# Optimization experiments

Hardware: AMD Instinct MI355X
Metric: run time of the kernel (lower is better)

## Reference

```python
"""Hybrid chunk-causal streaming encoder trunk, DEPTH layers, final RMSNorm.

Input  x: (BATCH, SEQ, D_MODEL) float32.  Output: (BATCH, SEQ, D_MODEL).
Even layers: parallel head groups of multi-head latent attention (MLA, low-rank
q / kv compression + decoupled rotary key, block-causal chunk mask) and
stick-breaking attention (no softmax, no positions, strictly causal), sharing one
combined input projection and one output projection (outputs concatenated).
Odd layers: chunked band attention (own chunk + 8 previous chunks) with a learned
per-head bias indexed by clipped relative distance.
Every layer: pre-RMSNorm -> mixer -> residual add, pre-RMSNorm -> SwiGLU -> residual add.
"""
import functools
import jax, jax.numpy as jnp
from jax import lax

D_MODEL = 1024
BATCH = 8
SEQ = 2048
DEPTH = 2

CHUNK = 64
Q_BLOCK = 128
MLA_HEADS = 8
MLA_NOPE = 64
MLA_ROPE = 32
MLA_V = 64
Q_LORA = 384
KV_LORA = 256
ROPE_THETA = 10000.0
SB_HEADS = 8
SB_DIM = 64
C_HEADS = 16
C_DIM = 64
LEFT_CHUNKS = 8
BAND = (LEFT_CHUNKS + 1) * CHUNK
REL_CLIP = 256
D_FF = -(-8 * D_MODEL // (3 * 256)) * 256
EVEN_IN = Q_LORA + KV_LORA + MLA_ROPE + 3 * SB_HEADS * SB_DIM
MIX_EVEN = MLA_HEADS * MLA_V + SB_HEADS * SB_DIM
MIX_ODD = C_HEADS * C_DIM
N_EVEN = (DEPTH + 1) // 2
N_ODD = DEPTH // 2
RMS_EPS = 1e-6


def rms_norm(x, g):
    x32 = x.astype(jnp.float32)
    y = x32 * lax.rsqrt(jnp.mean(x32 * x32, axis=-1, keepdims=True) + RMS_EPS)
    return (y * g.astype(jnp.float32)).astype(x.dtype)


def rope_tables(seq, dim):
    pos = jnp.arange(seq, dtype=jnp.float32)
    inv_freq = ROPE_THETA ** (-jnp.arange(0, dim, 2, dtype=jnp.float32) / dim)
    ang = pos[:, None] * inv_freq[None, :]
    return jnp.cos(ang), jnp.sin(ang)


def apply_rope(x, cos, sin):
    half = x.shape[-1] // 2
    c, s = cos.astype(x.dtype), sin.astype(x.dtype)
    x1, x2 = x[..., :half], x[..., half:]
    return jnp.concatenate([x1 * c - x2 * s, x2 * c + x1 * s], axis=-1)


def swiglu(u, w_gate, w_up, w_down):
    return (jax.nn.silu(u @ w_gate) * (u @ w_up)) @ w_down


def mla_stick_breaking_mixer(u, w_in, g_cq, w_uq, g_ckv, w_ukv, w_out):
    """Parallel head groups: MLA (8 heads) | stick-breaking (8 heads). u: (B,S,D)."""
    bsz, seq, _ = u.shape
    proj = u @ w_in
    o1 = Q_LORA
    o2 = o1 + KV_LORA
    o3 = o2 + MLA_ROPE
    nb = SB_HEADS * SB_DIM
    c_q, c_kv, k_r = proj[..., :o1], proj[..., o1:o2], proj[..., o2:o3]
    q_b = proj[..., o3:o3 + nb].reshape(bsz, seq, SB_HEADS, SB_DIM)
    k_b = proj[..., o3 + nb:o3 + 2 * nb].reshape(bsz, seq, SB_HEADS, SB_DIM)
    v_b = proj[..., o3 + 2 * nb:].reshape(bsz, seq, SB_HEADS, SB_DIM)

    cos, sin = rope_tables(seq, MLA_ROPE)
    q_a = (rms_norm(c_q, g_cq) @ w_uq).reshape(bsz, seq, MLA_HEADS, MLA_NOPE + MLA_ROPE)
    q_a = jnp.concatenate([q_a[..., :MLA_NOPE],
                           apply_rope(q_a[..., MLA_NOPE:], cos[:, None, :], sin[:, None, :])], axis=-1)
    kv = (rms_norm(c_kv, g_ckv) @ w_ukv).reshape(bsz, seq, MLA_HEADS, MLA_NOPE + MLA_V)
    k_rope = apply_rope(k_r, cos, sin)
    k_a = jnp.concatenate([kv[..., :MLA_NOPE],
                           jnp.broadcast_to(k_rope[:, :, None, :], (bsz, seq, MLA_HEADS, MLA_ROPE))], axis=-1)
    v_a = kv[..., MLA_NOPE:]
    scale_a = (MLA_NOPE + MLA_ROPE) ** -0.5
    scale_b = SB_DIM ** -0.5

    outs_a, outs_b = [], []
    for blk in range(seq // Q_BLOCK):
        t0 = blk * Q_BLOCK
        kend = t0 + Q_BLOCK
        t_pos = t0 + jnp.arange(Q_BLOCK)[:, None]
        s_pos = jnp.arange(kend)[None, :]
        s_a = jnp.einsum('bqhd,bkhd->bhqk', q_a[:, t0:kend], k_a[:, :kend]).astype(jnp.float32) * scale_a
        chunk_ok = (s_pos // CHUNK) <= (t_pos // CHUNK)
        p_a = jax.nn.softmax(jnp.where(chunk_ok, s_a, -jnp.inf), axis=-1)
        outs_a.append(jnp.einsum('bhqk,bkhd->bqhd', p_a.astype(v_a.dtype), v_a[:, :kend]))
        z = jnp.einsum('bqhd,bkhd->bhqk', q_b[:, t0:kend], k_b[:, :kend]).astype(jnp.float32) * scale_b
        before = s_pos < t_pos
        log_keep = jnp.where(before, jax.nn.log_sigmoid(-z), 0.0)
        log_between = lax.cumsum(log_keep, axis=3, reverse=True) - log_keep
        w_b = jnp.where(before, jnp.exp(jax.nn.log_sigmoid(z) + log_between), 0.0)
        outs_b.append(jnp.einsum('bhqk,bkhd->bqhd', w_b.astype(v_b.dtype), v_b[:, :kend]))

    o_a = jnp.concatenate(outs_a, axis=1).reshape(bsz, seq, MLA_HEADS * MLA_V)
    o_b = jnp.concatenate(outs_b, axis=1).reshape(bsz, seq, SB_HEADS * SB_DIM)
    return jnp.concatenate([o_a, o_b], axis=-1) @ w_out


def chunk_band_mixer(u, w_qkv, rel_bias, w_out):
    """Each chunk attends to itself and the previous LEFT_CHUNKS chunks. u: (B,S,D)."""
    bsz, seq, _ = u.shape
    n_chunks = seq // CHUNK
    qkv = (u @ w_qkv).reshape(bsz, n_chunks, CHUNK, 3, C_HEADS, C_DIM)
    q, k, v = qkv[:, :, :, 0], qkv[:, :, :, 1], qkv[:, :, :, 2]
    pad = ((0, 0), (LEFT_CHUNKS, 0), (0, 0), (0, 0), (0, 0))
    k_p = jnp.pad(k, pad)
    v_p = jnp.pad(v, pad)
    scores = jnp.concatenate(
        [jnp.einsum('bnqhd,bnkhd->bnhqk', q, k_p[:, i:i + n_chunks]) for i in range(LEFT_CHUNKS + 1)],
        axis=-1).astype(jnp.float32) * (C_DIM ** -0.5)
    q_in = jnp.arange(CHUNK)[:, None]
    j = jnp.arange(BAND)[None, :]
    rel = (LEFT_CHUNKS - j // CHUNK) * CHUNK + q_in - j % CHUNK
    bias = rel_bias[:, jnp.clip(rel, -REL_CLIP, REL_CLIP) + REL_CLIP]
    valid = (jnp.arange(n_chunks)[:, None] - LEFT_CHUNKS + j // CHUNK) >= 0
    scores = scores + bias.astype(jnp.float32)[None, None]
    p = jax.nn.softmax(jnp.where(valid[None, :, None, None, :], scores, -jnp.inf), axis=-1).astype(v.dtype)
    parts = [jnp.einsum('bnhqk,bnkhd->bnqhd', p[..., i * CHUNK:(i + 1) * CHUNK], v_p[:, i:i + n_chunks])
             for i in range(LEFT_CHUNKS + 1)]
    o = functools.reduce(jnp.add, parts)
    return o.reshape(bsz, seq, MIX_ODD) @ w_out


def setup_inputs(seed: int = 0) -> dict:
    key = jax.random.key(seed)
    ks = jax.random.split(key, 17)
    f32 = jnp.float32

    def nrm(k, shape, fan_in):
        return jax.random.normal(k, shape, f32) * (fan_in ** -0.5)

    def gain(k, shape):
        return 1.0 + 0.05 * jax.random.normal(k, shape, f32)

    return {
        "x": jax.random.normal(ks[0], (BATCH, SEQ, D_MODEL), f32),
        "ev_w_in": nrm(ks[1], (N_EVEN, D_MODEL, EVEN_IN), D_MODEL),
        "ev_g_cq": gain(ks[2], (N_EVEN, Q_LORA)),
        "ev_w_uq": nrm(ks[3], (N_EVEN, Q_LORA, MLA_HEADS * (MLA_NOPE + MLA_ROPE)), Q_LORA),
        "ev_g_ckv": gain(ks[4], (N_EVEN, KV_LORA)),
        "ev_w_ukv": nrm(ks[5], (N_EVEN, KV_LORA, MLA_HEADS * (MLA_NOPE + MLA_V)), KV_LORA),
        "ev_w_out": nrm(ks[6], (N_EVEN, MIX_EVEN, D_MODEL), MIX_EVEN),
        "od_w_qkv": nrm(ks[7], (N_ODD, D_MODEL, 3 * MIX_ODD), D_MODEL),
        "od_rel_bias": 0.1 * jax.random.normal(ks[8], (N_ODD, C_HEADS, 2 * REL_CLIP + 1), f32),
        "od_w_out": nrm(ks[9], (N_ODD, MIX_ODD, D_MODEL), MIX_ODD),
        "g_mix": gain(ks[10], (DEPTH, D_MODEL)),
        "g_ffn": gain(ks[11], (DEPTH, D_MODEL)),
        "w_gate": nrm(ks[12], (DEPTH, D_MODEL, D_FF), D_MODEL),
        "w_up": nrm(ks[13], (DEPTH, D_MODEL, D_FF), D_MODEL),
        "w_down": nrm(ks[14], (DEPTH, D_FF, D_MODEL), D_FF),
        "g_final": gain(ks[15], (D_MODEL,)),
    }


def reference(x, ev_w_in, ev_g_cq, ev_w_uq, ev_g_ckv, ev_w_ukv, ev_w_out,
              od_w_qkv, od_rel_bias, od_w_out, g_mix, g_ffn, w_gate, w_up, w_down, g_final):
    h = x
    for layer in range(DEPTH):
        u = rms_norm(h, g_mix[layer])
        if layer % 2 == 0:
            i = layer // 2
            h = h + mla_stick_breaking_mixer(u, ev_w_in[i], ev_g_cq[i], ev_w_uq[i],
                                             ev_g_ckv[i], ev_w_ukv[i], ev_w_out[i])
        else:
            i = layer // 2
            h = h + chunk_band_mixer(u, od_w_qkv[i], od_rel_bias[i], od_w_out[i])
        u = rms_norm(h, g_ffn[layer])
        h = h + swiglu(u, w_gate[layer], w_up[layer], w_down[layer])
    return rms_norm(h, g_final)
```

## Files before the change

kernel.hip:

```cpp
#include <hip/hip_runtime.h>
#include <hip/hip_cooperative_groups.h>
#include <cstdio>
#include <cstdint>
namespace cg = cooperative_groups;
#define REP_MLA 1
#define REP_SB 1
#define REP_BAND 1
#define REP_GU 1

#define LAS __attribute__((address_space(3)))
typedef unsigned short bf16_t;
typedef short bf16x8 __attribute__((ext_vector_type(8)));
typedef float f32x4 __attribute__((ext_vector_type(4)));
typedef float f32x2 __attribute__((ext_vector_type(2)));
typedef unsigned u32x4 __attribute__((ext_vector_type(4)));
typedef unsigned u32x2 __attribute__((ext_vector_type(2)));

constexpr int MTOK = 16384, SEQ = 2048, DM = 1024, DFF = 2816;
constexpr int NPROJ = 2208, NPROJ_P = 2304;
constexpr int C_CKV = 384, C_KR = 640, C_QB = 672, C_KB = 1184, C_VB = 1696;
constexpr int NQA = 768, NKVA = 1024, NQKV = 3072;
constexpr float RMS_EPS = 1e-6f;
constexpr float LOG2E = 1.4426950408889634f;
constexpr float QSCALE_A = 0.10206207261596577f * LOG2E;
constexpr float QSCALE_C = 0.125f * LOG2E;

constexpr size_t KiB = 1024, MiB = 1u << 20;
constexpr size_t WS_SSQ = 0;
constexpr size_t WS_ROPE = 512 * KiB;
constexpr size_t WS_CTL = 768 * KiB, CTL_BYTES = 16 * KiB;
constexpr size_t WS_WIN = 1 * MiB;
constexpr size_t WS_WUQ = WS_WIN + (size_t)NPROJ_P * DM * 2;
constexpr size_t WS_WUKV = WS_WUQ + (size_t)NQA * 384 * 2;
constexpr size_t WS_WO0 = WS_WUKV + (size_t)NKVA * 256 * 2;
constexpr size_t WS_WGU0 = WS_WO0 + (size_t)DM * DM * 2;
constexpr size_t WS_WD0 = WS_WGU0 + (size_t)2 * DFF * DM * 2;
constexpr size_t WS_WQKV = WS_WD0 + (size_t)DM * DFF * 2;
constexpr size_t WS_WO1 = WS_WQKV + (size_t)NQKV * DM * 2;
constexpr size_t WS_WGU1 = WS_WO1 + (size_t)DM * DM * 2;
constexpr size_t WS_WD1 = WS_WGU1 + (size_t)2 * DFF * DM * 2;
constexpr size_t WS_WEND = WS_WD1 + (size_t)DM * DFF * 2;
constexpr size_t WS_HB = 50 * MiB;
constexpr size_t WS_A = 82 * MiB;
constexpr size_t WS_ATT = 178 * MiB;
constexpr size_t WS_END = 210 * MiB;
static_assert(WS_WEND <= WS_HB, "weights fit");
constexpr size_t OUT_QA = 0, OUT_KVA = 24 * MiB;

constexpr int NTHREADS = 512;
constexpr int LDS_BYTES = 147456;

__device__ __forceinline__ unsigned cvt_pk_bf16(float lo, float hi) { unsigned r; asm volatile("v_cvt_pk_bf16_f32 %0, %1, %2" : "=v"(r) : "v"(lo), "v"(hi)); return r; }
__device__ __forceinline__ float bflo(unsigned w) { return __uint_as_float(w << 16); }
__device__ __forceinline__ float bfhi(unsigned w) { return __uint_as_float(w & 0xffff0000u); }
__device__ __forceinline__ void unpack8(const u32x4 w, float* f) {
    f[0] = bflo(w.x); f[1] = bfhi(w.x); f[2] = bflo(w.y); f[3] = bfhi(w.y); f[4] = bflo(w.z); f[5] = bfhi(w.z); f[6] = bflo(w.w); f[7] = bfhi(w.w);
}
__device__ __forceinline__ float wave_sum(float v) {
#pragma unroll
    for (int o = 1; o < 64; o <<= 1) v += __shfl_xor(v, o);
    return v;
}
__device__ __forceinline__ float dot4(const f32x4 a) { return (a[0] * a[0] + a[1] * a[1]) + (a[2] * a[2] + a[3] * a[3]); }

struct Unit { int pm, pn; };


template <int MODE> struct EpiScale {
    static constexpr bool PERM = false, AFTER_DRAIN = false;
    bf16_t* O; int ldc; const float* ssq_in; float inv_n; float* ssq_a; float* ssq_b; const f32x2* rope;
    __device__ __forceinline__ void operator()(const f32x4 (&acc)[2][2][4][2], const Unit& u, int wr, int wc, int fr, int fq) const {
        const int cb0 = u.pn * 256 + wc * 32;
#pragma unroll
        for (int ai = 0; ai < 2; ++ai)
#pragma unroll
            for (int m = 0; m < 4; ++m) {
                const int row = u.pm * 256 + ai * 128 + wr * 64 + m * 16 + fr;
                const float r = rsqrtf(ssq_in[row] * inv_n + RMS_EPS);
                const int pos = row & (SEQ - 1);
#pragma unroll
                for (int bj = 0; bj < 2; ++bj) {
                    const int cb = cb0 + 128 * bj;
                    float sc = r;
                    if (MODE == 1) sc *= QSCALE_A;
                    if (MODE == 3) { if (cb < 1024) sc *= QSCALE_C; }
                    f32x4 v0 = acc[ai][bj][m][0] * sc, v1 = acc[ai][bj][m][1] * sc;
                    bool ropeg = false;
                    if (MODE == 0) ropeg = (cb == C_KR);
                    if (MODE == 1) ropeg = ((cb % 96) == 64);
                    if (ropeg) {
#pragma unroll
                        for (int j = 0; j < 4; ++j) { const f32x2 cs = rope[pos * 16 + 4 * fq + j]; const float x1 = v0[j], x2 = v1[j]; v0[j] = x1 * cs.x - x2 * cs.y; v1[j] = x2 * cs.x + x1 * cs.y; }
                    }
                    if (MODE == 0) {
                        if (cb < C_KR) { float s = dot4(v0) + dot4(v1); s += __shfl_xor(s, 16); s += __shfl_xor(s, 32); if (fq == 0) atomicAdd((cb < C_CKV ? ssq_a : ssq_b) + row, s); }
                    }
                    bf16_t* p = O + (size_t)row * ldc + cb + 4 * fq;
                    u32x2 w0, w1; w0.x = cvt_pk_bf16(v0[0], v0[1]); w0.y = cvt_pk_bf16(v0[2], v0[3]); w1.x = cvt_pk_bf16(v1[0], v1[1]); w1.y = cvt_pk_bf16(v1[2], v1[3]);
                    *(u32x2*)p = w0; *(u32x2*)(p + 16) = w1;
                }
                asm volatile("" ::: "memory");
            }
    }
};

struct EpiResid {
    static constexpr bool PERM = false, AFTER_DRAIN = false;
    bf16_t* hb; float* ssq;
    __device__ __forceinline__ void operator()(const f32x4 (&acc)[2][2][4][2], const Unit& u, int wr, int wc, int fr, int fq) const {
#pragma unroll
        for (int ai = 0; ai < 2; ++ai)
#pragma unroll
            for (int m = 0; m < 4; ++m) {
                const int row = u.pm * 256 + ai * 128 + wr * 64 + m * 16 + fr;
                float s = 0.f;
                u32x2 b[2][2];
#pragma unroll
                for (int bj = 0; bj < 2; ++bj)
#pragma unroll
                    for (int n = 0; n < 2; ++n) b[bj][n] = *(const u32x2*)(hb + (size_t)row * DM + u.pn * 256 + bj * 128 + wc * 32 + 16 * n + 4 * fq);
#pragma unroll
                for (int bj = 0; bj < 2; ++bj)
#pragma unroll
                    for (int n = 0; n < 2; ++n) {
                        const size_t off = (size_t)row * DM + u.pn * 256 + bj * 128 + wc * 32 + 16 * n + 4 * fq;
                        const f32x4 a = acc[ai][bj][m][n];
                        f32x4 h; h[0] = bflo(b[bj][n].x) + a[0]; h[1] = bfhi(b[bj][n].x) + a[1]; h[2] = bflo(b[bj][n].y) + a[2]; h[3] = bfhi(b[bj][n].y) + a[3];
                        u32x2 w; w.x = cvt_pk_bf16(h[0], h[1]); w.y = cvt_pk_bf16(h[2], h[3]); *(u32x2*)(hb + off) = w;
                        s += dot4(h);
                    }
                s += __shfl_xor(s, 16); s += __shfl_xor(s, 32);
                if (fq == 0) atomicAdd(ssq + row, s);
                asm volatile("" ::: "memory");
            }
    }
};

struct EpiSwiglu {
    static constexpr bool PERM = true, AFTER_DRAIN = false;
    bf16_t* O; const float* ssq_in;
    __device__ __forceinline__ void operator()(const f32x4 (&acc)[2][2][4][2], const Unit& u, int wr, int wc, int fr, int fq) const {
#pragma unroll
        for (int ai = 0; ai < 2; ++ai)
#pragma unroll
            for (int m = 0; m < 4; ++m) {
                const int row = u.pm * 256 + ai * 128 + wr * 64 + m * 16 + fr;
                const float r = rsqrtf(ssq_in[row] * (1.0f / DM) + RMS_EPS);
                float a[8];
#pragma unroll
                for (int n = 0; n < 2; ++n)
#pragma unroll
                    for (int j = 0; j < 4; ++j) { const float g = acc[ai][0][m][n][j] * r, uu = acc[ai][1][m][n][j] * r; a[4 * n + j] = g * __builtin_amdgcn_rcpf(1.0f + __expf(-g)) * uu; }
                u32x4 w; w.x = cvt_pk_bf16(a[0], a[1]); w.y = cvt_pk_bf16(a[2], a[3]); w.z = cvt_pk_bf16(a[4], a[5]); w.w = cvt_pk_bf16(a[6], a[7]);
                *(u32x4*)(O + (size_t)row * DFF + u.pn * 128 + wc * 32 + 8 * fq) = w;
                asm volatile("" ::: "memory");
            }
    }
};

__host__ __device__ __forceinline__ int perm32(int rho) { const int n = rho >> 4, i = rho & 15; return 8 * (i >> 2) + 4 * n + (i & 3); }
template <class Epi>
__device__ __forceinline__ void gemm_naive(const bf16_t* A, int lda, const bf16_t* Bt, int ldb, int nM, int nN, int K, const Epi& E) {
    constexpr bool PERM = Epi::PERM;
    const int tid = threadIdx.x, wid = tid >> 6, lane = tid & 63, wr = wid >> 2, wc = wid & 3, fr = lane & 15, fq = lane >> 4;
    for (int unit = blockIdx.x; unit < nM * nN; unit += gridDim.x) {
        Unit u; u.pm = unit / nN; u.pn = unit % nN;
        f32x4 acc[2][2][4][2];
#pragma unroll
        for (int a = 0; a < 2; ++a)
#pragma unroll
// ... 25 lines not shown
        E(acc, u, wr, wc, fr, fq);
    }
}

#define PG8_LAS __attribute__((address_space(3)))
constexpr int BM = 256, BK = 64, HALF = 128, HTB = HALF * BK * 2  , STAGE_BYTES = 8 * HTB, NXCD = 8, WGM = 8;
__host__ __device__ __forceinline__ int lds_byte(int r, int c) { const int st = (r >> 4) * 2 + (c >> 5), rr = r & 15, cc = c & 31, ob = rr * 64 + cc * 2; return st * 1024 + (ob ^ (((ob >> 9) & 1) << 5)); }
__host__ __device__ __forceinline__ void stage_rc(int b, int& R, int& C) { const int st = b / 1024, sb = b % 1024, swz = sb ^ (((sb >> 9) & 1) << 5); R = (st >> 1) * 16 + swz / 64; C = (st & 1) * 32 + (swz % 64) / 2; }
struct Gemm { const bf16_t* A; const bf16_t* Bt; int M, N, K, lda, ldb; };
struct StaticOrder {
    int nM, nN, nwg, G, c;
    __host__ __device__ void init(int M, int N, int G_, int c_) { nM = M / BM; nN = N / BM; nwg = nM * nN; G = G_; c = c_; }
    __host__ __device__ bool next(int i, Unit& u) const {
        const long L = (long)i * G + c; if (L >= nwg) return false;
        int wgid = (int)L; { const int q = nwg / NXCD, r = nwg % NXCD, xcd = wgid % NXCD, off = wgid / NXCD; wgid = (xcd < r ? xcd * (q + 1) : r * (q + 1) + (xcd - r) * q) + off; }
        const int nig = WGM * nN, gid = wgid / nig, fm = gid * WGM, gsz = (nM - fm) < WGM ? (nM - fm) : WGM;
        u.pm = fm + ((wgid % nig) % gsz); u.pn = (wgid % nig) / gsz; return true;
    }
    __device__ __forceinline__ void a_ready(const Unit&) const {}
    __device__ __forceinline__ void done(const Unit&) const {}
};
template <class Epi, class Sched, bool ALIGN_EPI = false, bool SP2 = false>
__device__ __forceinline__ void gemm_phase(PG8_LAS unsigned char* lds, const Gemm g, const Sched& S, const Epi& E) {
    const int tid = threadIdx.x, wid = __builtin_amdgcn_readfirstlane(tid >> 6), lane = tid & 63, wr = wid >> 2, wc = wid & 3, fr = lane & 15, fq = lane >> 4;
    const int K = g.K, nt = K / BK;
    unsigned voffA[2], voffB[2];
#pragma unroll
    for (int i = 0; i < 2; ++i) { int R, C; stage_rc(tid * 16 + i * 8192, R, C); const int Rb = Epi::PERM ? ((R & ~31) + perm32(R & 31)) : R;
        voffA[i] = (unsigned)(R * g.lda + C) * 2u; voffB[i] = (unsigned)(Rb * g.ldb + C) * 2u; }
    const size_t kstep = (size_t)(BK * 2);
    const size_t hstepA = (size_t)HALF * g.lda * 2, hstepB = (size_t)HALF * g.ldb * 2;
    const size_t tstepA = 2 * hstepA, tstepB = 2 * hstepB;
    const unsigned ldsw = (unsigned)wid * 1024u;
    const int aoff = lds_byte(wr * 64 + fr, fq * 8), boff = lds_byte(wc * 32 + fr, fq * 8);
#define PG8_SA(b, h) (((b) * 2 + (h)) * HTB)
#define PG8_SB(b, h) ((4 + (b) * 2 + (h)) * HTB)
#define PG8_STAGE(bufoff, gbase, voff) do { _Pragma("unroll") for (int _i = 0; _i < 2; ++_i) \
        __builtin_amdgcn_global_load_lds((const unsigned*)((const char*)(gbase) + (voff)[_i]), (PG8_LAS unsigned*)(lds + (bufoff) + ldsw + _i * 8192), 16, 0, 0); } while (0)
#define PG8_LDA(dst, b, h) do { _Pragma("unroll") for (int m = 0; m < 4; ++m) _Pragma("unroll") for (int k = 0; k < 2; ++k) dst[m][k] = *(const PG8_LAS bf16x8*)(lds + PG8_SA(b, h) + aoff + m * 2048 + k * 1024); } while (0)
#define PG8_LDB(dst, b, h) do { _Pragma("unroll") for (int n = 0; n < 2; ++n) _Pragma("unroll") for (int k = 0; k < 2; ++k) dst[n][k] = *(const PG8_LAS bf16x8*)(lds + PG8_SB(b, h) + boff + n * 2048 + k * 1024); } while (0)
#define PG8_MMA(ai, bj, At, Bt) do { __builtin_amdgcn_s_setprio(1); _Pragma("unroll") for (int m = 0; m < 4; ++m) _Pragma("unroll") for (int n = 0; n < 2; ++n) _Pragma("unroll") for (int k = 0; k < 2; ++k) \
        acc[ai][bj][m][n] = __builtin_amdgcn_mfma_f32_16x16x32_bf16(Bt[n][k], At[m][k], acc[ai][bj][m][n], 0, 0, 0); __builtin_amdgcn_s_setprio(0); } while (0)
#define PG8_WAIT_V(n) asm volatile("s_waitcnt vmcnt(" #n ")" ::: "memory")
#define PG8_WAIT_L(n) asm volatile("s_waitcnt lgkmcnt(" #n ")" ::: "memory")
#define PG8_BAR __builtin_amdgcn_s_barrier()
#define PG8_SCHED __builtin_amdgcn_sched_barrier(0)
    Unit cur, nxt; int ui = 0;
// ... 78 lines not shown
    PG8_WAIT_V(0);
    if constexpr (!ALIGN_EPI) { if (wr == 0) PG8_BAR; }
    PG8_BAR;
    if constexpr (Epi::AFTER_DRAIN) { E.fused(acc, cur, wr, wc, fr, fq, lds, wid, lane); S.done(cur); }
#undef PG8_SA
#undef PG8_SB
#undef PG8_STAGE
#undef PG8_LDA
#undef PG8_LDB
#undef PG8_MMA
#undef PG8_WAIT_V
#undef PG8_WAIT_L
#undef PG8_BAR
#undef PG8_SCHED
}
template <class Epi>
__device__ __forceinline__ void gemm_fast(LAS unsigned char* lds, const bf16_t* A, int lda, const bf16_t* Bt, int ldb, int M, int N, int K, const Epi& E) {
    Gemm g{A, Bt, M, N, K, lda, ldb}; StaticOrder S; S.init(M, N, (int)gridDim.x, (int)blockIdx.x);
    gemm_phase<Epi, StaticOrder, true, true>(lds, g, S, E);
}

__device__ __forceinline__ void p0_item(const float* W, int K, int N, const float* g, bf16_t* WT, int ldt, int mode, LAS float* scr, int item, int lane) {
    const int nblk = N / 32, kb = item / nblk, nb = item % nblk, k0 = 64 * kb, n0 = 32 * nb;
#pragma unroll 8
    for (int i = 0; i < 32; ++i) { const int kk = 2 * i + (lane >> 5); const float gs = g ? g[k0 + kk] : 1.0f; scr[kk * 33 + (lane & 31)] = W[(size_t)(k0 + kk) * N + n0 + (lane & 31)] * gs; }
    asm volatile("s_waitcnt lgkmcnt(0)" ::: "memory");
    const int c = lane & 7;
#pragma unroll
    for (int j = 0; j < 4; ++j) {
        const int n = (lane >> 3) + 8 * j; const LAS float* s = scr + (8 * c) * 33 + n;
        u32x4 o; o.x = cvt_pk_bf16(s[0 * 33], s[1 * 33]); o.y = cvt_pk_bf16(s[2 * 33], s[3 * 33]); o.z = cvt_pk_bf16(s[4 * 33], s[5 * 33]); o.w = cvt_pk_bf16(s[6 * 33], s[7 * 33]);
        const int nn = n0 + n; const int row = (mode == 0) ? nn : ((nn >> 7) * 256 + (mode == 2 ? 128 : 0) + (nn & 127));
        *(u32x4*)(WT + (size_t)row * ldt + k0 + 8 * c) = o;
    }
    asm volatile("s_waitcnt lgkmcnt(0)" ::: "memory");
}


typedef float f32x16 __attribute__((ext_vector_type(16)));
constexpr int AT_VSTR = 72;
constexpr int AT_KBUF = 64 * 104 * 2, AT_VBUF = 64 * AT_VSTR * 2;
constexpr int AT_OFF_K = 0, AT_OFF_V = 2 * AT_KBUF, AT_OFF_BIAS = 2 * AT_KBUF + 2 * AT_VBUF, AT_OFF_FLAG = AT_OFF_BIAS + 2304;
__device__ __forceinline__ int crow16(int r, int hi) { return (r & 3) + 8 * (r >> 2) + 4 * hi; }
__device__ __forceinline__ int vperm(int key) { const int k16 = key & 15; return (key & ~15) + 8 * ((k16 >> 2) & 1) + 4 * (k16 >> 3) + (k16 & 3); }
__device__ __forceinline__ bf16x8 pack8(float a0, float a1, float a2, float a3, float a4, float a5, float a6, float a7) {
    u32x4 w; w.x = cvt_pk_bf16(a0, a1); w.y = cvt_pk_bf16(a2, a3); w.z = cvt_pk_bf16(a4, a5); w.w = cvt_pk_bf16(a6, a7); return __builtin_bit_cast(bf16x8, w);
}

template <int MODE>
__device__ __forceinline__ void attn_unit(LAS unsigned char* lds, int q0, const bf16_t* Qp, int ldq, const bf16_t* Kp, int ldk, const bf16_t* Krp, int ldkr, const bf16_t* Vp, int ldv, bf16_t* Op, const float* bias_g) {
    constexpr int DQK = (MODE == 0) ? 96 : 64, NDD = DQK / 16, KSTR = DQK + 8;
    const int tid = threadIdx.x, lane = tid & 63, wid = __builtin_amdgcn_readfirstlane(tid >> 6), l31 = lane & 31, hi = lane >> 5;
    const int t0w = q0 + 32 * wid, trow = t0w + l31, nq = t0w >> 6;
    LAS float* biasl = (LAS float*)(lds + AT_OFF_BIAS);
    LAS int* flags = (LAS int*)(lds + AT_OFF_FLAG);
    if (MODE == 2) { for (int i = tid; i < 513; i += NTHREADS) biasl[i] = bias_g[i] * LOG2E; }
    bf16x8 qf[NDD];
#pragma unroll
    for (int dd = 0; dd < NDD; ++dd) qf[dd] = *(const bf16x8*)(Qp + (size_t)trow * ldq + 16 * dd + 8 * hi);
    f32x16 o0, o1;
#pragma unroll
    for (int r = 0; r < 16; ++r) { o0[r] = 0.f; o1[r] = 0.f; }
    float mrow = -1e30f, lrow = 0.f, carry = 0.f;
    const int kt_hi = (q0 + 255) >> 6;
    int kt_lo = 0; if (MODE == 2) { kt_lo = (q0 >> 6) - 8; if (kt_lo < 0) kt_lo = 0; }
    const int nt = kt_hi - kt_lo + 1;
    const int skey = tid >> 3, sch = tid & 7, rkey = tid >> 2, rch = tid & 3;
    const int vcol = vperm(lane);
    u32x4 kreg, krreg, vreg;
#define AT_KT(i) ((MODE == 1) ? (kt_hi - (i)) : (kt_lo + (i)))
#define AT_LOAD(kt) do { const size_t kb_ = (size_t)(kt) * 64; \
        kreg = *(const u32x4*)(Kp + (kb_ + skey) * ldk + sch * 8); \
        if (MODE == 0) { if (tid < 256) krreg = *(const u32x4*)(Krp + (kb_ + rkey) * ldkr + rch * 8); } \
        vreg = *(const u32x4*)(Vp + (kb_ + lane) * ldv + wid * 8); } while (0)
#define AT_STORE(bufi) do { LAS bf16_t* Ks_ = (LAS bf16_t*)(lds + AT_OFF_K + (bufi) * AT_KBUF); LAS bf16_t* Vt_ = (LAS bf16_t*)(lds + AT_OFF_V + (bufi) * AT_VBUF); \
// ... 267 lines not shown
            const size_t kr = (size_t)(b * SEQ + s);
            const bf16_t* kp = QKV + kr * NQKV + 1024 + h * 64; const bf16_t* vp = QKV + kr * NQKV + 2048 + h * 64;
            float sc = 0.f;
#pragma unroll
            for (int c = 0; c < 8; ++c) { float k[8]; unpack8(*(const u32x4*)(kp + c * 8), k);
#pragma unroll
                for (int e = 0; e < 8; ++e) sc += q[c * 8 + e] * k[e]; }
            int rel = t - s; rel = rel > 256 ? 256 : (rel < -256 ? -256 : rel);
            sc += bias[rel] * LOG2E;
            const float mn = fmaxf(mx, sc), al = __builtin_amdgcn_exp2f(mx - mn), p = __builtin_amdgcn_exp2f(sc - mn);
            l = l * al + p; mx = mn;
#pragma unroll
            for (int c = 0; c < 8; ++c) { float v[8]; unpack8(*(const u32x4*)(vp + c * 8), v);
#pragma unroll
                for (int e = 0; e < 8; ++e) o[c * 8 + e] = o[c * 8 + e] * al + p * v[e]; }
        }
        const float inv = 1.0f / l;
#pragma unroll
        for (int c = 0; c < 8; ++c) { u32x4 wv; wv.x = cvt_pk_bf16(o[c * 8] * inv, o[c * 8 + 1] * inv); wv.y = cvt_pk_bf16(o[c * 8 + 2] * inv, o[c * 8 + 3] * inv); wv.z = cvt_pk_bf16(o[c * 8 + 4] * inv, o[c * 8 + 5] * inv); wv.w = cvt_pk_bf16(o[c * 8 + 6] * inv, o[c * 8 + 7] * inv);
            *(u32x4*)(O + (size_t)row * DM + h * 64 + c * 8) = wv; }
    }
}

__global__ void __launch_bounds__(NTHREADS) fwd_megakernel(Args args) {
    extern __shared__ __attribute__((aligned(16))) unsigned char lds[];
#ifdef USE_CG_SYNC
    cg::grid_group grid = cg::this_grid();
#define GRID_SYNC() grid.sync()
#else
    { volatile LAS unsigned* st0 = (volatile LAS unsigned*)((LAS unsigned char*)lds + LDS_BYTES - 64); if (threadIdx.x == 0) { st0[0] = 0u; st0[1] = 0u; } }
    __syncthreads();
    const XcdBarrier xbar = xcd_barrier_post((unsigned*)(args.ws + WS_CTL), (volatile LAS unsigned*)((LAS unsigned char*)lds + LDS_BYTES - 64));
#define GRID_SYNC() xcd_barrier(xbar)
#endif
#ifdef USE_NAIVE_GEMM
#define GEMM(A, lda, Bt, ldb, M, N, K, E) gemm_naive(A, lda, Bt, ldb, (M) / 256, (N) / 256, K, E)
#else
#define GEMM(A, lda, Bt, ldb, M, N, K, E) gemm_fast((LAS unsigned char*)lds, A, lda, Bt, ldb, M, N, K, E)
#endif
    const int G = gridDim.x;
    const int vcu = (G % 8 == 0) ? (int)(blockIdx.x % 8) * (G / 8) + (int)(blockIdx.x / 8) : (int)blockIdx.x;
    LAS unsigned char* ldsp = (LAS unsigned char*)lds;
    unsigned char* ws = args.ws;
    const float* x = args.in[0];
    float* out = args.out;
    float* ssq = (float*)(ws + WS_SSQ);
    f32x2* rope = (f32x2*)(ws + WS_ROPE);
    bf16_t* Win = (bf16_t*)(ws + WS_WIN); bf16_t* Wuq = (bf16_t*)(ws + WS_WUQ); bf16_t* Wukv = (bf16_t*)(ws + WS_WUKV); bf16_t* Wo0 = (bf16_t*)(ws + WS_WO0);
    bf16_t* Wgu0 = (bf16_t*)(ws + WS_WGU0); bf16_t* Wd0 = (bf16_t*)(ws + WS_WD0); bf16_t* Wqkv = (bf16_t*)(ws + WS_WQKV); bf16_t* Wo1 = (bf16_t*)(ws + WS_WO1);
    bf16_t* Wgu1 = (bf16_t*)(ws + WS_WGU1); bf16_t* Wd1 = (bf16_t*)(ws + WS_WD1);
    bf16_t* HB = (bf16_t*)(ws + WS_HB); bf16_t* PROJ = (bf16_t*)(ws + WS_A); bf16_t* QKV = (bf16_t*)(ws + WS_A); bf16_t* ACT = (bf16_t*)(ws + WS_A); bf16_t* ATT = (bf16_t*)(ws + WS_ATT);
    bf16_t* QA = (bf16_t*)((unsigned char*)out + OUT_QA); bf16_t* KVA = (bf16_t*)((unsigned char*)out + OUT_KVA);

    {
        const int tid = threadIdx.x, lane = tid & 63, wave = __builtin_amdgcn_readfirstlane(tid >> 6);
        LAS float* scr = (LAS float*)((LAS unsigned char*)lds + wave * 16384);
        const int gw = blockIdx.x * 8 + wave, NGW = G * 8;
        const float* g_mix = args.in[10]; const float* g_ffn = args.in[11];
        constexpr int I_IN = 16 * (NPROJ / 32), I_UQ = 6 * 24, I_UKV = 4 * 32, I_O = 16 * 32, I_G = 16 * 88, I_D = 44 * 32, I_QKV = 16 * 96;
        constexpr int NITEMS = I_IN + I_UQ + I_UKV + I_O + 2 * I_G + I_D + I_QKV + I_O + 2 * I_G + I_D;
        for (int it = gw; it < NITEMS; it += NGW) {
            int r = it;
            if (r < I_IN) { p0_item(args.in[1], DM, NPROJ, g_mix, Win, DM, 0, scr, r, lane); continue; } r -= I_IN;
            if (r < I_UQ) { p0_item(args.in[3], 384, NQA, args.in[2], Wuq, 384, 0, scr, r, lane); continue; } r -= I_UQ;
            if (r < I_UKV) { p0_item(args.in[5], 256, NKVA, args.in[4], Wukv, 256, 0, scr, r, lane); continue; } r -= I_UKV;
            if (r < I_O) { p0_item(args.in[6], DM, DM, nullptr, Wo0, DM, 0, scr, r, lane); continue; } r -= I_O;
            if (r < I_G) { p0_item(args.in[12], DM, DFF, g_ffn, Wgu0, DM, 1, scr, r, lane); continue; } r -= I_G;
            if (r < I_G) { p0_item(args.in[13], DM, DFF, g_ffn, Wgu0, DM, 2, scr, r, lane); continue; } r -= I_G;
            if (r < I_D) { p0_item(args.in[14], DFF, DM, nullptr, Wd0, DFF, 0, scr, r, lane); continue; } r -= I_D;
            if (r < I_QKV) { p0_item(args.in[7], DM, NQKV, g_mix + DM, Wqkv, DM, 0, scr, r, lane); continue; } r -= I_QKV;
            if (r < I_O) { p0_item(args.in[9], DM, DM, nullptr, Wo1, DM, 0, scr, r, lane); continue; } r -= I_O;
            if (r < I_G) { p0_item(args.in[12] + (size_t)DM * DFF, DM, DFF, g_ffn + DM, Wgu1, DM, 1, scr, r, lane); continue; } r -= I_G;
            if (r < I_G) { p0_item(args.in[13] + (size_t)DM * DFF, DM, DFF, g_ffn + DM, Wgu1, DM, 2, scr, r, lane); continue; } r -= I_G;
            p0_item(args.in[14] + (size_t)DFF * DM, DFF, DM, nullptr, Wd1, DFF, 0, scr, r, lane);
        }
        for (int i = blockIdx.x * NTHREADS + tid; i < (NPROJ_P - NPROJ) * DM / 8; i += G * NTHREADS) ((u32x4*)(Win + (size_t)NPROJ * DM))[i] = (u32x4){0u, 0u, 0u, 0u};
        for (int i = blockIdx.x * NTHREADS + tid; i < 6 * MTOK; i += G * NTHREADS) ssq[MTOK + i] = 0.f;
        for (int i = blockIdx.x * NTHREADS + tid; i < SEQ * 16; i += G * NTHREADS) {
            const int pos = i >> 4, fi = i & 15;
            const float inv_freq = __builtin_amdgcn_exp2f(-(float)fi * (13.287712379549449f / 16.0f));
            const float ang = (float)pos * inv_freq;
            float tr = ang * 0.15915494309189535f; tr -= floorf(tr);
            rope[i] = (f32x2){__builtin_amdgcn_cosf(tr), __builtin_amdgcn_sinf(tr)};
        }
        for (int m = gw; m < MTOK; m += NGW) {
            const f32x4* xr = (const f32x4*)(x + (size_t)m * DM) + lane; f32x4 v[4]; float s = 0.f;
#pragma unroll
            for (int j = 0; j < 4; ++j) { v[j] = xr[64 * j]; s += dot4(v[j]); }
            s = wave_sum(s);
            if (lane == 0) ssq[m] = s;
#pragma unroll
            for (int j = 0; j < 4; ++j) { u32x2 w; w.x = cvt_pk_bf16(v[j][0], v[j][1]); w.y = cvt_pk_bf16(v[j][2], v[j][3]); *((u32x2*)(HB + (size_t)m * DM) + lane + 64 * j) = w; }
        }
    }
    GRID_SYNC();
    { EpiScale<0> E{PROJ, NPROJ_P, ssq, 1.0f / DM, ssq + MTOK, ssq + 2 * MTOK, rope}; GEMM(HB, DM, Win, DM, MTOK, NPROJ_P, DM, E); }
    GRID_SYNC();
    { EpiScale<1> E{QA, NQA, ssq + MTOK, 1.0f / 384, nullptr, nullptr, rope}; GEMM(PROJ, NPROJ_P, Wuq, 384, MTOK, NQA, 384, E); }
    { EpiScale<2> E{KVA, NKVA, ssq + 2 * MTOK, 1.0f / 256, nullptr, nullptr, rope}; GEMM(PROJ + C_CKV, NPROJ_P, Wukv, 256, MTOK, NKVA, 256, E); }
    GRID_SYNC();
#ifdef NAIVE_ATTN
    attn_mla_naive(QA, KVA, PROJ, ATT);
    attn_sb_naive(PROJ, ATT);
#else
    for (int u = vcu; u < 256; u += G) {
        const int bh = u >> 2, j = u & 3, b = bh >> 3, h = bh & 7;
        const size_t rb = (size_t)b * SEQ;
        for (int k = 0; k < 2 * REP_MLA; ++k) { const int qt = (k & 1) ? 7 - j : j;
            attn_unit<0>(ldsp, 256 * qt, QA + rb * NQA + h * 96, NQA, KVA + rb * NKVA + h * 128, NKVA, PROJ + rb * NPROJ_P + C_KR, NPROJ_P, KVA + rb * NKVA + h * 128 + 64, NKVA, ATT + rb * DM + h * 64, nullptr); }
        for (int k = 0; k < 2 * REP_SB; ++k) { const int qt = (k & 1) ? 7 - j : j;
            attn_unit<1>(ldsp, 256 * qt, PROJ + rb * NPROJ_P + C_QB + h * 64, NPROJ_P, PROJ + rb * NPROJ_P + C_KB + h * 64, NPROJ_P, nullptr, 0, PROJ + rb * NPROJ_P + C_VB + h * 64, NPROJ_P, ATT + rb * DM + 512 + h * 64, nullptr); }
    }
#endif
    GRID_SYNC();
    { EpiResid E{HB, ssq + 3 * MTOK}; GEMM(ATT, DM, Wo0, DM, MTOK, DM, DM, E); }
    GRID_SYNC();
    for (int rep = 0; rep < REP_GU; ++rep) { EpiSwiglu E{ACT, ssq + 3 * MTOK}; GEMM(HB, DM, Wgu0, DM, MTOK, 2 * DFF, DM, E); }
    GRID_SYNC();
    { EpiResid E{HB, ssq + 4 * MTOK}; GEMM(ACT, DFF, Wd0, DFF, MTOK, DM, DFF, E); }
    GRID_SYNC();
    { EpiScale<3> E{QKV, NQKV, ssq + 4 * MTOK, 1.0f / DM, nullptr, nullptr, rope}; GEMM(HB, DM, Wqkv, DM, MTOK, NQKV, DM, E); }
    GRID_SYNC();
#ifdef NAIVE_ATTN
    attn_band_naive(QKV, args.in[8], ATT);
#else
    for (int u = vcu; u < 256; u += G) {
        const int bh = u >> 1, half = u & 1, b = bh >> 4, h = bh & 15;
        const size_t rb = (size_t)b * SEQ;
        for (int k = 0; k < 4 * REP_BAND; ++k)
            attn_unit<2>(ldsp, 256 * (4 * half + (k & 3)), QKV + rb * NQKV + h * 64, NQKV, QKV + rb * NQKV + 1024 + h * 64, NQKV, nullptr, 0, QKV + rb * NQKV + 2048 + h * 64, NQKV, ATT + rb * DM + h * 64, args.in[8] + h * 513);
    }
#endif
    GRID_SYNC();
    { EpiResid E{HB, ssq + 5 * MTOK}; GEMM(ATT, DM, Wo1, DM, MTOK, DM, DM, E); }
    GRID_SYNC();
    { EpiSwiglu E{ACT, ssq + 5 * MTOK}; GEMM(HB, DM, Wgu1, DM, MTOK, 2 * DFF, DM, E); }
    GRID_SYNC();
    { EpiResid E{HB, ssq + 6 * MTOK}; GEMM(ACT, DFF, Wd1, DFF, MTOK, DM, DFF, E); }
    GRID_SYNC();
    {
        const int tid = threadIdx.x, lane = tid & 63, wave = __builtin_amdgcn_readfirstlane(tid >> 6); (void)tid;
        const int gw = blockIdx.x * 8 + wave, NGW = G * 8;
        const f32x4* gf = (const f32x4*)args.in[15] + lane;
        for (int m = gw; m < MTOK; m += NGW) {
            const float r = rsqrtf(ssq[6 * MTOK + m] * (1.0f / DM) + RMS_EPS);
            f32x4* p = (f32x4*)(out + (size_t)m * DM) + lane; const u32x2* hp = (const u32x2*)(HB + (size_t)m * DM) + lane;
#pragma unroll
            for (int j = 0; j < 4; ++j) { const u32x2 hv = hp[64 * j]; const f32x4 g4 = gf[64 * j]; f32x4 o; o[0] = bflo(hv.x) * r * g4[0]; o[1] = bfhi(hv.x) * r * g4[1]; o[2] = bflo(hv.y) * r * g4[2]; o[3] = bfhi(hv.y) * r * g4[3]; p[64 * j] = o; }
        }
    }
}

extern "C" void kernel_launch(void* const* d_in, const int* in_sizes, int n_in, void* d_out, int out_size, void* d_ws, size_t ws_size, hipStream_t stream) {
    static int grid = 0;
    if (grid == 0) {
        int dev = 0, cus = 0, per_cu = 0;
        hipGetDevice(&dev);
        hipDeviceGetAttribute(&cus, hipDeviceAttributeMultiprocessorCount, dev);
        hipFuncSetAttribute((const void*)fwd_megakernel, hipFuncAttributeMaxDynamicSharedMemorySize, LDS_BYTES);
        hipOccupancyMaxActiveBlocksPerMultiprocessor(&per_cu, (const void*)fwd_megakernel, NTHREADS, LDS_BYTES);
        if (per_cu < 1) per_cu = 1;
        if (per_cu > 1) per_cu = 1;
        grid = cus * per_cu;
        if (n_in != 16 || out_size != MTOK * DM || ws_size < WS_END) { fprintf(stderr, "kernel_launch: unexpected shapes n_in %d out %d ws %zu\n", n_in, out_size, ws_size); }
    }
    Args a{};
    for (int i = 0; i < 16; ++i) a.in[i] = (const float*)d_in[i];
    a.out = (float*)d_out; a.ws = (unsigned char*)d_ws;
// ... 6 lines not shown
```

Before: 1.168 ms.

## Defer weight conversion into GEMM phase tails and use fixed-point SSQ atomics

Only the weights needed by the first projection GEMMs are converted in the prologue. The remaining fp32-to-bf16 weight conversions move into tails that run on blocks left idle after earlier GEMM phases, so they overlap with useful work instead of delaying the first GEMM. Row sum-of-squares accumulators become 64-bit fixed-point integer atomics, which makes the reductions deterministic and moves their storage to a new workspace region. The conversion loads are also vectorised to 16-byte reads. The offload path only runs when the grid is exactly 256 blocks, and the fixed-point encoding assumes non-negative values that fit in 32 integer bits.

```diff
diff --git a/kernel.hip b/kernel.hip
--- a/kernel.hip
+++ b/kernel.hip
@@ -26,7 +26,7 @@
 constexpr float QSCALE_C = 0.125f * LOG2E;
 
 constexpr size_t KiB = 1024, MiB = 1u << 20;
-constexpr size_t WS_SSQ = 0;
+constexpr size_t WS_SSQ = 216 * MiB;
 constexpr size_t WS_ROPE = 512 * KiB;
 constexpr size_t WS_CTL = 768 * KiB, CTL_BYTES = 16 * KiB;
 constexpr size_t WS_WIN = 1 * MiB;
@@ -43,7 +43,8 @@
 constexpr size_t WS_HB = 50 * MiB;
 constexpr size_t WS_A = 82 * MiB;
 constexpr size_t WS_ATT = 178 * MiB;
-constexpr size_t WS_END = 210 * MiB;
+constexpr size_t WS_SSQP = 210 * MiB;
+constexpr size_t WS_END = 218 * MiB;
 static_assert(WS_WEND <= WS_HB, "weights fit");
 constexpr size_t OUT_QA = 0, OUT_KVA = 24 * MiB;
 
@@ -64,11 +65,15 @@
 __device__ __forceinline__ float dot4(const f32x4 a) { return (a[0] * a[0] + a[1] * a[1]) + (a[2] * a[2] + a[3] * a[3]); }
 
 struct Unit { int pm, pn; };
+typedef unsigned long long u64;
+__device__ __forceinline__ u64 ssq_fix(float s) { const unsigned hi = (unsigned)s; const unsigned lo = (unsigned)((s - (float)hi) * 4294967296.0f); return ((u64)hi << 32) | (u64)lo; }
+__device__ __forceinline__ float ssq_get(const u64* p, int row) { const u64 v = p[row]; return (float)(unsigned)(v >> 32) + (float)(unsigned)v * 2.3283064365386963e-10f; }
+__device__ __forceinline__ void ssq_add(u64* p, int row, float s) { atomicAdd(p + row, ssq_fix(s)); }
 
 
 template <int MODE> struct EpiScale {
     static constexpr bool PERM = false, AFTER_DRAIN = false;
-    bf16_t* O; int ldc; const float* ssq_in; float inv_n; float* ssq_a; float* ssq_b; const f32x2* rope;
+    bf16_t* O; int ldc; const u64* ssq_in; float inv_n; u64* ssq_a; u64* ssq_b; const f32x2* rope;
     __device__ __forceinline__ void operator()(const f32x4 (&acc)[2][2][4][2], const Unit& u, int wr, int wc, int fr, int fq) const {
         const int cb0 = u.pn * 256 + wc * 32;
 #pragma unroll
@@ -76,7 +81,7 @@
 #pragma unroll
             for (int m = 0; m < 4; ++m) {
                 const int row = u.pm * 256 + ai * 128 + wr * 64 + m * 16 + fr;
-                const float r = rsqrtf(ssq_in[row] * inv_n + RMS_EPS);
+                const float r = rsqrtf(ssq_get(ssq_in, row) * inv_n + RMS_EPS);
                 const int pos = row & (SEQ - 1);
 #pragma unroll
                 for (int bj = 0; bj < 2; ++bj) {
@@ -93,7 +98,7 @@
                         for (int j = 0; j < 4; ++j) { const f32x2 cs = rope[pos * 16 + 4 * fq + j]; const float x1 = v0[j], x2 = v1[j]; v0[j] = x1 * cs.x - x2 * cs.y; v1[j] = x2 * cs.x + x1 * cs.y; }
                     }
                     if (MODE == 0) {
-                        if (cb < C_KR) { float s = dot4(v0) + dot4(v1); s += __shfl_xor(s, 16); s += __shfl_xor(s, 32); if (fq == 0) atomicAdd((cb < C_CKV ? ssq_a : ssq_b) + row, s); }
+                        if (cb < C_KR) { float s = dot4(v0) + dot4(v1); s += __shfl_xor(s, 16); s += __shfl_xor(s, 32); if (fq == 0) ssq_add(cb < C_CKV ? ssq_a : ssq_b, row, s); }
                     }
                     bf16_t* p = O + (size_t)row * ldc + cb + 4 * fq;
                     u32x2 w0, w1; w0.x = cvt_pk_bf16(v0[0], v0[1]); w0.y = cvt_pk_bf16(v0[2], v0[3]); w1.x = cvt_pk_bf16(v1[0], v1[1]); w1.y = cvt_pk_bf16(v1[2], v1[3]);
@@ -106,7 +111,7 @@
 
 struct EpiResid {
     static constexpr bool PERM = false, AFTER_DRAIN = false;
-    bf16_t* hb; float* ssq;
+    bf16_t* hb; u64* ssq;
     __device__ __forceinline__ void operator()(const f32x4 (&acc)[2][2][4][2], const Unit& u, int wr, int wc, int fr, int fq) const {
 #pragma unroll
         for (int ai = 0; ai < 2; ++ai)
@@ -130,7 +135,7 @@
                         s += dot4(h);
                     }
                 s += __shfl_xor(s, 16); s += __shfl_xor(s, 32);
-                if (fq == 0) atomicAdd(ssq + row, s);
+                if (fq == 0) ssq_add(ssq, row, s);
                 asm volatile("" ::: "memory");
             }
     }
@@ -138,14 +143,14 @@
 
 struct EpiSwiglu {
     static constexpr bool PERM = true, AFTER_DRAIN = false;
-    bf16_t* O; const float* ssq_in;
+    bf16_t* O; const u64* ssq_in;
     __device__ __forceinline__ void operator()(const f32x4 (&acc)[2][2][4][2], const Unit& u, int wr, int wc, int fr, int fq) const {
 #pragma unroll
         for (int ai = 0; ai < 2; ++ai)
 #pragma unroll
             for (int m = 0; m < 4; ++m) {
                 const int row = u.pm * 256 + ai * 128 + wr * 64 + m * 16 + fr;
-                const float r = rsqrtf(ssq_in[row] * (1.0f / DM) + RMS_EPS);
+                const float r = rsqrtf(ssq_get(ssq_in, row) * (1.0f / DM) + RMS_EPS);
                 float a[8];
 #pragma unroll
                 for (int n = 0; n < 2; ++n)
@@ -217,7 +222,8 @@
 };
 template <class Epi, class Sched, bool ALIGN_EPI = false, bool SP2 = false>
 __device__ __forceinline__ void gemm_phase(PG8_LAS unsigned char* lds, const Gemm g, const Sched& S, const Epi& E) {
-    const int tid = threadIdx.x, wid = __builtin_amdgcn_readfirstlane(tid >> 6), lane = tid & 63, wr = wid >> 2, wc = wid & 3, fr = lane & 15, fq = lane >> 4;
+    int tid_ = threadIdx.x; asm volatile("" : "+v"(tid_));
+    const int tid = tid_, wid = __builtin_amdgcn_readfirstlane(tid >> 6), lane = tid & 63, wr = wid >> 2, wc = wid & 3, fr = lane & 15, fq = lane >> 4;
     const int K = g.K, nt = K / BK;
     unsigned voffA[2], voffB[2];
 #pragma unroll
@@ -342,8 +348,11 @@
 
 __device__ __forceinline__ void p0_item(const float* W, int K, int N, const float* g, bf16_t* WT, int ldt, int mode, LAS float* scr, int item, int lane) {
     const int nblk = N / 32, kb = item / nblk, nb = item % nblk, k0 = 64 * kb, n0 = 32 * nb;
-#pragma unroll 8
-    for (int i = 0; i < 32; ++i) { const int kk = 2 * i + (lane >> 5); const float gs = g ? g[k0 + kk] : 1.0f; scr[kk * 33 + (lane & 31)] = W[(size_t)(k0 + kk) * N + n0 + (lane & 31)] * gs; }
+    { const int kr = lane >> 3, ch = lane & 7; f32x4 v[8];
+#pragma unroll
+      for (int i = 0; i < 8; ++i) v[i] = *(const f32x4*)(W + (size_t)(k0 + 8 * i + kr) * N + n0 + 4 * ch);
+#pragma unroll
+      for (int i = 0; i < 8; ++i) { const int kk = 8 * i + kr; const float gs = g ? g[k0 + kk] : 1.0f; LAS float* d = scr + kk * 33 + 4 * ch; d[0] = v[i][0] * gs; d[1] = v[i][1] * gs; d[2] = v[i][2] * gs; d[3] = v[i][3] * gs; } }
     asm volatile("s_waitcnt lgkmcnt(0)" ::: "memory");
     const int c = lane & 7;
 #pragma unroll
@@ -370,7 +379,8 @@
 template <int MODE>
 __device__ __forceinline__ void attn_unit(LAS unsigned char* lds, int q0, const bf16_t* Qp, int ldq, const bf16_t* Kp, int ldk, const bf16_t* Krp, int ldkr, const bf16_t* Vp, int ldv, bf16_t* Op, const float* bias_g) {
     constexpr int DQK = (MODE == 0) ? 96 : 64, NDD = DQK / 16, KSTR = DQK + 8;
-    const int tid = threadIdx.x, lane = tid & 63, wid = __builtin_amdgcn_readfirstlane(tid >> 6), l31 = lane & 31, hi = lane >> 5;
+    int tid_ = threadIdx.x; asm volatile("" : "+v"(tid_));
+    const int tid = tid_, lane = tid & 63, wid = __builtin_amdgcn_readfirstlane(tid >> 6), l31 = lane & 31, hi = lane >> 5;
     const int t0w = q0 + 32 * wid, trow = t0w + l31, nq = t0w >> 6;
     LAS float* biasl = (LAS float*)(lds + AT_OFF_BIAS);
     LAS int* flags = (LAS int*)(lds + AT_OFF_FLAG);
@@ -684,6 +694,25 @@
     }
 }
 
+constexpr int I_IN = 16 * (NPROJ / 32), I_UQ = 6 * 24, I_UKV = 4 * 32, I_O = 16 * 32, I_G = 16 * 88, I_D = 44 * 32, I_QKV = 16 * 96;
+constexpr int CV_R0 = I_IN + I_UQ + I_UKV, CV_R1 = CV_R0 + I_O + 2 * I_G + I_D + I_QKV + I_O, CV_NITEMS = CV_R1 + 2 * I_G + I_D;
+#define CONV_ITEM(it_) do { int r = (it_); \
+        if (r < I_IN) { p0_item(args.in[1], DM, NPROJ, args.in[10], Win, DM, 0, scr, r, lane); break; } r -= I_IN; \
+        if (r < I_UQ) { p0_item(args.in[3], 384, NQA, args.in[2], Wuq, 384, 0, scr, r, lane); break; } r -= I_UQ; \
+        if (r < I_UKV) { p0_item(args.in[5], 256, NKVA, args.in[4], Wukv, 256, 0, scr, r, lane); break; } r -= I_UKV; \
+        if (r < I_O) { p0_item(args.in[6], DM, DM, nullptr, Wo0, DM, 0, scr, r, lane); break; } r -= I_O; \
+        if (r < I_G) { p0_item(args.in[12], DM, DFF, args.in[11], Wgu0, DM, 1, scr, r, lane); break; } r -= I_G; \
+        if (r < I_G) { p0_item(args.in[13], DM, DFF, args.in[11], Wgu0, DM, 2, scr, r, lane); break; } r -= I_G; \
+        if (r < I_D) { p0_item(args.in[14], DFF, DM, nullptr, Wd0, DFF, 0, scr, r, lane); break; } r -= I_D; \
+        if (r < I_QKV) { p0_item(args.in[7], DM, NQKV, args.in[10] + DM, Wqkv, DM, 0, scr, r, lane); break; } r -= I_QKV; \
+        if (r < I_O) { p0_item(args.in[9], DM, DM, nullptr, Wo1, DM, 0, scr, r, lane); break; } r -= I_O; \
+        if (r < I_G) { p0_item(args.in[12] + (size_t)DM * DFF, DM, DFF, args.in[11] + DM, Wgu1, DM, 1, scr, r, lane); break; } r -= I_G; \
+        if (r < I_G) { p0_item(args.in[13] + (size_t)DM * DFF, DM, DFF, args.in[11] + DM, Wgu1, DM, 2, scr, r, lane); break; } r -= I_G; \
+        p0_item(args.in[14] + (size_t)DFF * DM, DFF, DM, nullptr, Wd1, DFF, 0, scr, r, lane); } while (0)
+#define CONV_TAIL(first, lo, hi) do { if (G == 256 && (int)blockIdx.x >= (first)) { int tid_c = threadIdx.x; asm volatile("" : "+v"(tid_c)); const int lane = tid_c & 63, wave = __builtin_amdgcn_readfirstlane(tid_c >> 6); \
+        LAS float* scr = (LAS float*)((LAS unsigned char*)lds + wave * 16384); \
+        for (int it = (lo) + ((int)blockIdx.x - (first)) * 8 + wave; it < (hi); it += (G - (first)) * 8) CONV_ITEM(it); } } while (0)
+
 __global__ void __launch_bounds__(NTHREADS) fwd_megakernel(Args args) {
     extern __shared__ __attribute__((aligned(16))) unsigned char lds[];
 #ifdef USE_CG_SYNC
@@ -706,7 +735,7 @@
     unsigned char* ws = args.ws;
     const float* x = args.in[0];
     float* out = args.out;
-    float* ssq = (float*)(ws + WS_SSQ);
+    u64* ssq = (u64*)(ws + WS_SSQ);
     f32x2* rope = (f32x2*)(ws + WS_ROPE);
     bf16_t* Win = (bf16_t*)(ws + WS_WIN); bf16_t* Wuq = (bf16_t*)(ws + WS_WUQ); bf16_t* Wukv = (bf16_t*)(ws + WS_WUKV); bf16_t* Wo0 = (bf16_t*)(ws + WS_WO0);
     bf16_t* Wgu0 = (bf16_t*)(ws + WS_WGU0); bf16_t* Wd0 = (bf16_t*)(ws + WS_WD0); bf16_t* Wqkv = (bf16_t*)(ws + WS_WQKV); bf16_t* Wo1 = (bf16_t*)(ws + WS_WO1);
@@ -718,26 +747,10 @@
         const int tid = threadIdx.x, lane = tid & 63, wave = __builtin_amdgcn_readfirstlane(tid >> 6);
         LAS float* scr = (LAS float*)((LAS unsigned char*)lds + wave * 16384);
         const int gw = blockIdx.x * 8 + wave, NGW = G * 8;
-        const float* g_mix = args.in[10]; const float* g_ffn = args.in[11];
-        constexpr int I_IN = 16 * (NPROJ / 32), I_UQ = 6 * 24, I_UKV = 4 * 32, I_O = 16 * 32, I_G = 16 * 88, I_D = 44 * 32, I_QKV = 16 * 96;
-        constexpr int NITEMS = I_IN + I_UQ + I_UKV + I_O + 2 * I_G + I_D + I_QKV + I_O + 2 * I_G + I_D;
-        for (int it = gw; it < NITEMS; it += NGW) {
-            int r = it;
-            if (r < I_IN) { p0_item(args.in[1], DM, NPROJ, g_mix, Win, DM, 0, scr, r, lane); continue; } r -= I_IN;
-            if (r < I_UQ) { p0_item(args.in[3], 384, NQA, args.in[2], Wuq, 384, 0, scr, r, lane); continue; } r -= I_UQ;
-            if (r < I_UKV) { p0_item(args.in[5], 256, NKVA, args.in[4], Wukv, 256, 0, scr, r, lane); continue; } r -= I_UKV;
-            if (r < I_O) { p0_item(args.in[6], DM, DM, nullptr, Wo0, DM, 0, scr, r, lane); continue; } r -= I_O;
-            if (r < I_G) { p0_item(args.in[12], DM, DFF, g_ffn, Wgu0, DM, 1, scr, r, lane); continue; } r -= I_G;
-            if (r < I_G) { p0_item(args.in[13], DM, DFF, g_ffn, Wgu0, DM, 2, scr, r, lane); continue; } r -= I_G;
-            if (r < I_D) { p0_item(args.in[14], DFF, DM, nullptr, Wd0, DFF, 0, scr, r, lane); continue; } r -= I_D;
-            if (r < I_QKV) { p0_item(args.in[7], DM, NQKV, g_mix + DM, Wqkv, DM, 0, scr, r, lane); continue; } r -= I_QKV;
-            if (r < I_O) { p0_item(args.in[9], DM, DM, nullptr, Wo1, DM, 0, scr, r, lane); continue; } r -= I_O;
-            if (r < I_G) { p0_item(args.in[12] + (size_t)DM * DFF, DM, DFF, g_ffn + DM, Wgu1, DM, 1, scr, r, lane); continue; } r -= I_G;
-            if (r < I_G) { p0_item(args.in[13] + (size_t)DM * DFF, DM, DFF, g_ffn + DM, Wgu1, DM, 2, scr, r, lane); continue; } r -= I_G;
-            p0_item(args.in[14] + (size_t)DFF * DM, DFF, DM, nullptr, Wd1, DFF, 0, scr, r, lane);
-        }
+        const bool offload = (G == 256);
+        for (int it = gw; it < (offload ? CV_R0 : CV_NITEMS); it += NGW) CONV_ITEM(it);
         for (int i = blockIdx.x * NTHREADS + tid; i < (NPROJ_P - NPROJ) * DM / 8; i += G * NTHREADS) ((u32x4*)(Win + (size_t)NPROJ * DM))[i] = (u32x4){0u, 0u, 0u, 0u};
-        for (int i = blockIdx.x * NTHREADS + tid; i < 6 * MTOK; i += G * NTHREADS) ssq[MTOK + i] = 0.f;
+        for (int i = blockIdx.x * NTHREADS + tid; i < 6 * MTOK; i += G * NTHREADS) ssq[MTOK + i] = 0ull;
         for (int i = blockIdx.x * NTHREADS + tid; i < SEQ * 16; i += G * NTHREADS) {
             const int pos = i >> 4, fi = i & 15;
             const float inv_freq = __builtin_amdgcn_exp2f(-(float)fi * (13.287712379549449f / 16.0f));
@@ -750,13 +763,14 @@
 #pragma unroll
             for (int j = 0; j < 4; ++j) { v[j] = xr[64 * j]; s += dot4(v[j]); }
             s = wave_sum(s);
-            if (lane == 0) ssq[m] = s;
+            if (lane == 0) ssq[m] = ssq_fix(s);
 #pragma unroll
             for (int j = 0; j < 4; ++j) { u32x2 w; w.x = cvt_pk_bf16(v[j][0], v[j][1]); w.y = cvt_pk_bf16(v[j][2], v[j][3]); *((u32x2*)(HB + (size_t)m * DM) + lane + 64 * j) = w; }
         }
     }
     GRID_SYNC();
     { EpiScale<0> E{PROJ, NPROJ_P, ssq, 1.0f / DM, ssq + MTOK, ssq + 2 * MTOK, rope}; GEMM(HB, DM, Win, DM, MTOK, NPROJ_P, DM, E); }
+    CONV_TAIL(64, CV_R0, CV_R1);
     GRID_SYNC();
     { EpiScale<1> E{QA, NQA, ssq + MTOK, 1.0f / 384, nullptr, nullptr, rope}; GEMM(PROJ, NPROJ_P, Wuq, 384, MTOK, NQA, 384, E); }
     { EpiScale<2> E{KVA, NKVA, ssq + 2 * MTOK, 1.0f / 256, nullptr, nullptr, rope}; GEMM(PROJ + C_CKV, NPROJ_P, Wukv, 256, MTOK, NKVA, 256, E); }
@@ -778,6 +792,7 @@
     { EpiResid E{HB, ssq + 3 * MTOK}; GEMM(ATT, DM, Wo0, DM, MTOK, DM, DM, E); }
     GRID_SYNC();
     for (int rep = 0; rep < REP_GU; ++rep) { EpiSwiglu E{ACT, ssq + 3 * MTOK}; GEMM(HB, DM, Wgu0, DM, MTOK, 2 * DFF, DM, E); }
+    CONV_TAIL(128, CV_R1, CV_NITEMS);
     GRID_SYNC();
     { EpiResid E{HB, ssq + 4 * MTOK}; GEMM(ACT, DFF, Wd0, DFF, MTOK, DM, DFF, E); }
     GRID_SYNC();
@@ -805,7 +820,7 @@
         const int gw = blockIdx.x * 8 + wave, NGW = G * 8;
         const f32x4* gf = (const f32x4*)args.in[15] + lane;
         for (int m = gw; m < MTOK; m += NGW) {
-            const float r = rsqrtf(ssq[6 * MTOK + m] * (1.0f / DM) + RMS_EPS);
+            const float r = rsqrtf(ssq_get(ssq + 6 * MTOK, m) * (1.0f / DM) + RMS_EPS);
             f32x4* p = (f32x4*)(out + (size_t)m * DM) + lane; const u32x2* hp = (const u32x2*)(HB + (size_t)m * DM) + lane;
 #pragma unroll
             for (int j = 0; j < 4; ++j) { const u32x2 hv = hp[64 * j]; const f32x4 g4 = gf[64 * j]; f32x4 o; o[0] = bflo(hv.x) * r * g4[0]; o[1] = bfhi(hv.x) * r * g4[1]; o[2] = bflo(hv.y) * r * g4[2]; o[3] = bfhi(hv.y) * r * g4[3]; p[64 * j] = o; }
```

New measurement: 1.117 ms. 1.05x faster.
